# Kernel tuning notes

Hardware: AMD Instinct MI355X
Metric: run time of the kernel (lower is better)

The kernel has to match this reference:

```python
"""Hybrid decoder layer stack: parallel MoBA block-sparse attention and differential attention branches
merged by per-channel sigmoid gates, a squared-ReLU MLP channel mixer, sandwich RMSNorm around every
sub-layer, and gated per-layer input embeddings.

Inputs:  x (BATCH, SEQ, D_MODEL) float32 residual stream; p (DEPTH, BATCH, SEQ, 256) float32 per-layer inputs;
         per-layer parameters stacked along a leading DEPTH axis.
Output:  (BATCH, SEQ, D_MODEL) residual stream after DEPTH layers.
"""
import math
import jax, jax.numpy as jnp
from jax import lax
import numpy as np

D_MODEL = 2048
BATCH = 2
SEQ = 16384
DEPTH = 1

HEAD_DIM = 128
MOBA_HEADS = D_MODEL // (2 * HEAD_DIM)
MOBA_BLOCK = 256
MOBA_TOPK = 3
MOBA_Q_CHUNK = 64
DIFF_HEADS = D_MODEL // (4 * HEAD_DIM)
DIFF_V_DIM = 2 * HEAD_DIM
DIFF_Q_BLOCK = 128
ROT_DIM = HEAD_DIM // 4
ROPE_THETA = 500000.0
D_FF = 4 * D_MODEL
PLE_DIM = 256
NORM_EPS = 1e-6
MOBA_WIDTH = MOBA_HEADS * HEAD_DIM
DIFF_QK_WIDTH = DIFF_HEADS * 2 * HEAD_DIM
DIFF_V_WIDTH = DIFF_HEADS * DIFF_V_DIM
IN_WIDTH = 3 * MOBA_WIDTH + 2 * DIFF_QK_WIDTH + DIFF_V_WIDTH + 2 * D_MODEL


F32 = jnp.float32


def rmsnorm(x, g):
    xf = x.astype(F32)
    y = xf * lax.rsqrt(jnp.mean(xf * xf, axis=-1, keepdims=True) + NORM_EPS)
    return (y * g.astype(F32)).astype(x.dtype)


def partial_rope(x, pos_f):
    half = ROT_DIM // 2
    inv_freq = 1.0 / (ROPE_THETA ** (jnp.arange(half, dtype=F32) * 2.0 / ROT_DIM))
    ang = pos_f[:, None] * inv_freq[None, :]
    cos, sin = jnp.cos(ang), jnp.sin(ang)
    xf = x.astype(F32)
    x1 = xf[..., :half]
    x2 = xf[..., half:ROT_DIM]
    out = jnp.concatenate([x1 * cos - x2 * sin, x2 * cos + x1 * sin, xf[..., ROT_DIM:]], axis=-1)
    return out.astype(x.dtype)


def moba_attention(q, k, v):
    B, H, S, Dh = q.shape
    nb = -(-S // MOBA_BLOCK)
    topk = min(MOBA_TOPK, nb)
    pad = nb * MOBA_BLOCK - S
    k_p = jnp.pad(k, ((0, 0), (0, 0), (0, pad), (0, 0)))
    v_p = jnp.pad(v, ((0, 0), (0, 0), (0, pad), (0, 0)))
    k_blk = k_p.reshape(B, H, nb, MOBA_BLOCK, Dh)
    v_blk = v_p.reshape(B, H, nb, MOBA_BLOCK, Dh)
    k_mean = jnp.mean(k_blk.astype(F32), axis=3)
    nc = S // MOBA_Q_CHUNK
    q_ch = jnp.moveaxis(q.reshape(B, H, nc, MOBA_Q_CHUNK, Dh), 2, 0)
    bi = jnp.arange(B)[:, None, None, None]
    hi = jnp.arange(H)[None, :, None, None]
    blk_ids = jnp.arange(nb)
    scale = Dh ** -0.5

    def chunk(args):
        ci, qc = args
        q_start = ci * MOBA_Q_CHUNK
        cur = q_start // MOBA_BLOCK
        gate = jnp.einsum('bhqd,bhnd->bhqn', qc.astype(F32), k_mean)
        gate = jnp.where(blk_ids < cur, gate, -jnp.inf)
        _, idx = lax.top_k(gate, topk)
        valid = idx < cur
        k_sel = k_blk[bi, hi, idx]
        v_sel = v_blk[bi, hi, idx]
        s_sel = jnp.einsum('bhqd,bhqjkd->bhqjk', qc, k_sel).astype(F32) * scale
        s_sel = jnp.where(valid[..., None], s_sel, -jnp.inf)
        s_sel = s_sel.reshape(B, H, MOBA_Q_CHUNK, topk * MOBA_BLOCK)
        own0 = cur * MOBA_BLOCK
        k_own = lax.dynamic_slice_in_dim(k_p, own0, MOBA_BLOCK, axis=2)
        v_own = lax.dynamic_slice_in_dim(v_p, own0, MOBA_BLOCK, axis=2)
        s_own = jnp.einsum('bhqd,bhkd->bhqk', qc, k_own).astype(F32) * scale
        q_pos = q_start + jnp.arange(MOBA_Q_CHUNK)
        k_pos = own0 + jnp.arange(MOBA_BLOCK)
        s_own = jnp.where(k_pos[None, :] <= q_pos[:, None], s_own, -jnp.inf)
        probs = jax.nn.softmax(jnp.concatenate([s_sel, s_own], axis=-1), axis=-1).astype(v.dtype)
        p_sel = probs[..., :topk * MOBA_BLOCK].reshape(B, H, MOBA_Q_CHUNK, topk, MOBA_BLOCK)
        p_own = probs[..., topk * MOBA_BLOCK:]
        return (jnp.einsum('bhqjk,bhqjkd->bhqd', p_sel, v_sel)
                + jnp.einsum('bhqk,bhkd->bhqd', p_own, v_own))

    out = lax.map(chunk, (jnp.arange(nc), q_ch))
    return jnp.moveaxis(out, 0, 2).reshape(B, H, S, Dh)


def diff_attention(q, k, v, lam, sub_g, lambda_init):
    B, H, _, S, Dh = q.shape
    nq = S // DIFF_Q_BLOCK
    q_bl = jnp.moveaxis(q.reshape(B, H, 2, nq, DIFF_Q_BLOCK, Dh), 3, 0)
    k_pos = jnp.arange(S)
    scale = Dh ** -0.5

    def block(args):
        bidx, qb = args
        s = jnp.einsum('bhcqd,bhckd->bhcqk', qb, k).astype(F32) * scale
        q_pos = bidx * DIFF_Q_BLOCK + jnp.arange(DIFF_Q_BLOCK)
        s = jnp.where(k_pos[None, :] <= q_pos[:, None], s, -jnp.inf)
        pr = jax.nn.softmax(s, axis=-1)
        attn = (pr[:, :, 0] - lam * pr[:, :, 1]).astype(v.dtype)
        return jnp.einsum('bhqk,bhkd->bhqd', attn, v)

    out = lax.map(block, (jnp.arange(nq), q_bl))
    out = jnp.moveaxis(out, 0, 2).reshape(B, H, S, DIFF_V_DIM)
    return (rmsnorm(out, sub_g) * (1.0 - lambda_init)).astype(v.dtype)


def setup_inputs(seed: int = 0) -> dict:
    key = jax.random.key(seed)
    ks = jax.random.split(key, 24)
    n = lambda k_, shape, s: jax.random.normal(k_, shape, F32) * s
    gain = lambda k_, dim: 1.0 + 0.02 * jax.random.normal(k_, (DEPTH, dim), F32)
    return {
        "x": n(ks[0], (BATCH, SEQ, D_MODEL), 1.0),
        "p": n(ks[1], (DEPTH, BATCH, SEQ, PLE_DIM), 1.0),
        "w_in": n(ks[2], (DEPTH, D_MODEL, IN_WIDTH), D_MODEL ** -0.5),
        "w_br_moba": n(ks[3], (DEPTH, MOBA_WIDTH, D_MODEL), MOBA_WIDTH ** -0.5),
        "w_br_diff": n(ks[4], (DEPTH, DIFF_V_WIDTH, D_MODEL), DIFF_V_WIDTH ** -0.5),
        "w_out": n(ks[5], (DEPTH, D_MODEL, D_MODEL), D_MODEL ** -0.5),
        "lambda_q1": n(ks[6], (DEPTH, HEAD_DIM), 0.1),
        "lambda_k1": n(ks[7], (DEPTH, HEAD_DIM), 0.1),
        "lambda_q2": n(ks[8], (DEPTH, HEAD_DIM), 0.1),
        "lambda_k2": n(ks[9], (DEPTH, HEAD_DIM), 0.1),
        "diff_subln_g": gain(ks[10], DIFF_V_DIM),
        "g_mix_pre": gain(ks[11], D_MODEL),
        "g_mix_post": gain(ks[12], D_MODEL),
        "w_up": n(ks[13], (DEPTH, D_MODEL, D_FF), D_MODEL ** -0.5),
        "w_down": n(ks[14], (DEPTH, D_FF, D_MODEL), D_FF ** -0.5),
        "g_mlp_pre": gain(ks[15], D_MODEL),
        "g_mlp_post": gain(ks[16], D_MODEL),
        "w_ple_proj": n(ks[17], (DEPTH, PLE_DIM, D_MODEL), PLE_DIM ** -0.5),
        "w_ple_gate": n(ks[18], (DEPTH, D_MODEL, D_MODEL), D_MODEL ** -0.5),
        "g_ple_pre": gain(ks[19], D_MODEL),
        "g_ple_post": gain(ks[20], D_MODEL),
    }


def reference(x, p, w_in, w_br_moba, w_br_diff, w_out, lambda_q1, lambda_k1, lambda_q2, lambda_k2,
              diff_subln_g, g_mix_pre, g_mix_post, w_up, w_down, g_mlp_pre, g_mlp_post,
              w_ple_proj, w_ple_gate, g_ple_pre, g_ple_post):
    B, S, _ = x.shape
    pos_f = jnp.arange(S, dtype=F32)
    widths = [MOBA_WIDTH, MOBA_WIDTH, MOBA_WIDTH, DIFF_QK_WIDTH, DIFF_QK_WIDTH, DIFF_V_WIDTH, D_MODEL]
    split_points = [int(v) for v in np.cumsum(widths)]
    h = x
    for i in range(DEPTH):
        lambda_init = 0.8 - 0.6 * math.exp(-0.3 * i)
        u = rmsnorm(h, g_mix_pre[i])
        proj = u @ w_in[i]
        qa, ka, va, qb, kb, vb, ga, gb = jnp.split(proj, split_points, axis=-1)
        to_heads = lambda t: t.reshape(B, S, MOBA_HEADS, HEAD_DIM).transpose(0, 2, 1, 3)
        qa = partial_rope(to_heads(qa), pos_f)
        ka = partial_rope(to_heads(ka), pos_f)
        va = to_heads(va)
        oa = moba_attention(qa, ka, va)
        to_sub = lambda t: t.reshape(B, S, DIFF_HEADS, 2, HEAD_DIM).transpose(0, 2, 3, 1, 4)
        qb = partial_rope(to_sub(qb), pos_f)
        kb = partial_rope(to_sub(kb), pos_f)
        vb = vb.reshape(B, S, DIFF_HEADS, DIFF_V_DIM).transpose(0, 2, 1, 3)
        lam = (jnp.exp(jnp.sum(lambda_q1[i].astype(F32) * lambda_k1[i].astype(F32)))
               - jnp.exp(jnp.sum(lambda_q2[i].astype(F32) * lambda_k2[i].astype(F32)))
               + lambda_init)
        ob = diff_attention(qb, kb, vb, lam, diff_subln_g[i], lambda_init)
        ya = oa.transpose(0, 2, 1, 3).reshape(B, S, MOBA_WIDTH) @ w_br_moba[i]
        yb = ob.transpose(0, 2, 1, 3).reshape(B, S, DIFF_V_WIDTH) @ w_br_diff[i]
        mixed = jax.nn.sigmoid(ga) * ya + jax.nn.sigmoid(gb) * yb
        h = h + rmsnorm(mixed @ w_out[i], g_mix_post[i])
        u2 = rmsnorm(h, g_mlp_pre[i])
        ff = jnp.square(jax.nn.relu(u2 @ w_up[i])) @ w_down[i]
        h = h + rmsnorm(ff, g_mlp_post[i])
        gate = jax.nn.sigmoid(rmsnorm(h, g_ple_pre[i]) @ w_ple_gate[i])
        e = (p[i] @ w_ple_proj[i]) * gate
        h = h + rmsnorm(e, g_ple_post[i])
    return h
```

## Files before the change

### kernel.hip

```cpp
#include <hip/hip_runtime.h>
#include <hip/hip_bf16.h>
#include <cstdio>
#include <cstdint>
#include <cmath>
namespace pg8 {
#define PG8_LAS __attribute__((address_space(3)))
typedef unsigned short bf16_t;
typedef short bf16x8 __attribute__((ext_vector_type(8)));
typedef float f32x4 __attribute__((ext_vector_type(4)));
typedef unsigned u32x4 __attribute__((ext_vector_type(4)));
constexpr int BM = 256, BK = 64, HALF = 128, HTB = HALF * BK * 2  , STAGE_BYTES = 8 * HTB, NXCD = 8, WGM = 8;

__host__ __device__ __forceinline__ int lds_byte(int r, int c) { const int st = (r >> 4) * 2 + (c >> 5), rr = r & 15, cc = c & 31, ob = rr * 64 + cc * 2; return st * 1024 + (ob ^ (((ob >> 9) & 1) << 5)); }
__host__ __device__ __forceinline__ void stage_rc(int b, int& R, int& C) { const int st = b / 1024, sb = b % 1024, swz = sb ^ (((sb >> 9) & 1) << 5); R = (st >> 1) * 16 + swz / 64; C = (st & 1) * 32 + (swz % 64) / 2; }
__host__ __device__ __forceinline__ int perm32(int rho) { const int n = rho >> 4, i = rho & 15; return 8 * (i >> 2) + 4 * n + (i & 3); }

struct Unit { int pm, pn; };
struct Gemm { const bf16_t* A; const bf16_t* Bt; int M, N, K; };

struct StaticOrder {
    int nM, nN, nwg, G, c;
    __host__ __device__ void init(int M, int N, int G_, int c_) { nM = M / BM; nN = N / BM; nwg = nM * nN; G = G_; c = c_; }
    __host__ __device__ bool next(int i, Unit& u) const {
        const long L = (long)i * G + c; if (L >= nwg) return false;
// ... 476 lines not shown
namespace cg = cooperative_groups;

constexpr int NWAVES = 8;
#ifndef MK_ONE_LAUNCH
#define MK_ONE_LAUNCH 1
#endif
constexpr int BATCH = 2, SEQ = 16384, T = BATCH * SEQ, DM = 2048, INW = 10240, DFF = 8192, PLE = 256;
constexpr int NH8 = 8;
constexpr float NORM_EPS = 1e-6f;
constexpr float LAMBDA_INIT = 0.2f;
constexpr int NPHASE = 19;

constexpr size_t MiB = 1u << 20;
constexpr size_t WS_ROPE = 1 * MiB;
constexpr size_t WS_KMEAN = 3 * MiB;
constexpr size_t WS_CNT = 0, WS_NBLK = 8192, WS_TAB = 65536;
constexpr size_t WS_BAR = 131072, WS_BAR_BYTES = 16384;
constexpr size_t WS_SEL = 4 * MiB;
constexpr int LSTR = 65536 + SEQ;
constexpr size_t WS_ROWL = 986 * MiB, WS_DSTL = 992 * MiB;
constexpr size_t WS_STATS = 1000 * MiB;
constexpr size_t WS_TOP = 1008 * MiB;
constexpr size_t WS_WIN = 8 * MiB, WS_WA = 48 * MiB, WS_WB = 52 * MiB, WS_WOUT = 56 * MiB, WS_WUP = 64 * MiB, WS_WDN = 96 * MiB, WS_WPG = 128 * MiB, WS_WPP = 136 * MiB;
constexpr size_t WS_PB = 138 * MiB;
constexpr size_t WS_XN = 154 * MiB;
constexpr size_t WS_OB = 154 * MiB;
constexpr size_t WS_QKV = 282 * MiB;
constexpr size_t SEC_ELEMS = (size_t)T * 1024;
constexpr size_t WS_SG = 666 * MiB;
constexpr size_t WS_OA = 922 * MiB;
constexpr size_t WS_MIX = 282 * MiB;
constexpr size_t WS_HID = 282 * MiB;
constexpr size_t WS_G3 = 282 * MiB;
constexpr size_t WS_H2 = 554 * MiB;
constexpr size_t WS_XN3 = 410 * MiB;
constexpr size_t WS_Y = 794 * MiB;
constexpr size_t WS_END = 986 * MiB;
static_assert(WS_HID + (size_t)T * DFF * 2 <= WS_Y && WS_Y + (size_t)T * DM * 2 <= WS_OA && WS_OA + (size_t)T * 1024 * 2 == WS_END, "ws map");

constexpr int RING_BYTES = 131072, LDS_BYTES = 147456;

#define GAS __attribute__((address_space(1)))
#define LAS __attribute__((address_space(3)))
typedef unsigned short bf16;
typedef unsigned v4u __attribute__((ext_vector_type(4)));
typedef unsigned v2u __attribute__((ext_vector_type(2)));
typedef float f32x4 __attribute__((ext_vector_type(4)));
#define LDS_WAIT() asm volatile("s_waitcnt lgkmcnt(0)" ::: "memory")
__device__ __forceinline__ unsigned f2bf(float f) { unsigned u = __builtin_bit_cast(unsigned, f); return (u + 0x7fffu + ((u >> 16) & 1u)) >> 16; }
__device__ __forceinline__ unsigned pk2(float lo, float hi) { return f2bf(lo) | (f2bf(hi) << 16); }
__device__ __forceinline__ float bflo(unsigned w) { return __uint_as_float(w << 16); }
__device__ __forceinline__ float bfhi(unsigned w) { return __uint_as_float(w & 0xffff0000u); }
__device__ __forceinline__ float wave_sum(float v) {
#pragma unroll
    for (int o = 1; o < 64; o <<= 1) v += __shfl_xor(v, o);
    return v;
}
template <class Tv> __device__ __forceinline__ Tv ntload(const Tv* p) { return __builtin_nontemporal_load(p); }
template <class Tv> __device__ __forceinline__ void ntstore(Tv v, Tv* p) { __builtin_nontemporal_store(v, p); }
__device__ __forceinline__ float sigmoidf_(float x) { return __builtin_amdgcn_rcpf(1.0f + __expf(-x)); }

namespace pg8 {
template <int MODE> struct EpiT {
    static constexpr bool PERM = true, AFTER_DRAIN = false;
    bf16_t* O; int ldo; const bf16_t* G; int ldg;
    __device__ __forceinline__ void operator()(const f32x4 (&acc)[2][2][4][2], const Unit& u, int wr, int wc, int fr, int fq) const {
// ... 20 lines not shown
};
struct EpiGate2 {
    static constexpr bool PERM = true, AFTER_DRAIN = false; static constexpr int MID_T = 16;
    bf16_t* O; const bf16_t* SGp;
    __device__ __forceinline__ void mid(f32x4 (&acc)[2][2][4][2], const Unit& u, int wr, int wc, int fr, int fq) const {
        int row0 = u.pm * BM + wr * 64 + fr; const int col0 = u.pn * BM + wc * 32 + 8 * fq;
        asm volatile("" : "+v"(row0));
        const bf16_t* gp = SGp + (size_t)row0 * 4096 + col0;
#pragma unroll
        for (int ai = 0; ai < 2; ++ai)
#pragma unroll
            for (int m = 0; m < 4; ++m) { const int ro = (ai * HALF + m * 16) * 4096;
#pragma unroll
                for (int bj = 0; bj < 2; ++bj) { const u32x4 a = *(const u32x4*)(gp + ro + bj * HALF), b = *(const u32x4*)(gp + ro + bj * HALF + 2048);
                    f32x4& v0 = acc[ai][bj][m][0]; f32x4& v1 = acc[ai][bj][m][1];
                    v0[0] *= bflo(a.x) * __builtin_amdgcn_rcpf(bflo(b.x)); v0[1] *= bfhi(a.x) * __builtin_amdgcn_rcpf(bfhi(b.x)); v0[2] *= bflo(a.y) * __builtin_amdgcn_rcpf(bflo(b.y)); v0[3] *= bfhi(a.y) * __builtin_amdgcn_rcpf(bfhi(b.y));
                    v1[0] *= bflo(a.z) * __builtin_amdgcn_rcpf(bflo(b.z)); v1[1] *= bfhi(a.z) * __builtin_amdgcn_rcpf(bfhi(b.z)); v1[2] *= bflo(a.w) * __builtin_amdgcn_rcpf(bflo(b.w)); v1[3] *= bfhi(a.w) * __builtin_amdgcn_rcpf(bfhi(b.w)); }
                if (m == 3) asm volatile("" ::: "memory"); }
    }
    __device__ __forceinline__ void operator()(const f32x4 (&acc)[2][2][4][2], const Unit& u, int wr, int wc, int fr, int fq) const {
        int row0 = u.pm * BM + wr * 64 + fr; const int col0 = u.pn * BM + wc * 32 + 8 * fq;
        asm volatile("" : "+v"(row0));
        const bf16_t* gp = SGp + (size_t)row0 * 4096 + 2048 + col0; bf16_t* op = O + (size_t)row0 * 2048 + col0;
#pragma unroll
        for (int ai = 0; ai < 2; ++ai)
#pragma unroll
            for (int m = 0; m < 4; ++m) { const int rr = ai * HALF + m * 16;
#pragma unroll
                for (int bj = 0; bj < 2; ++bj) { const u32x4 b = *(const u32x4*)(gp + rr * 4096 + bj * HALF); const f32x4 v0 = acc[ai][bj][m][0], v1 = acc[ai][bj][m][1];
                    u32x4 w; w.x = cvt_pk_bf16(v0[0] * bflo(b.x), v0[1] * bfhi(b.x)); w.y = cvt_pk_bf16(v0[2] * bflo(b.y), v0[3] * bfhi(b.y)); w.z = cvt_pk_bf16(v1[0] * bflo(b.z), v1[1] * bfhi(b.z)); w.w = cvt_pk_bf16(v1[2] * bflo(b.w), v1[3] * bfhi(b.w));
                    *(u32x4*)(op + rr * 2048 + bj * HALF) = w; } }
    }
};
struct EpiPle {
    static constexpr bool PERM = true, AFTER_DRAIN = false; static constexpr int MID_T = 32;
    bf16_t* O; bf16_t* Gp;
    __device__ __forceinline__ void mid(f32x4 (&acc)[2][2][4][2], const Unit& u, int wr, int wc, int fr, int fq) const {
        int row0 = u.pm * BM + wr * 64 + fr; const int col0 = u.pn * BM + wc * 32 + 8 * fq;
        asm volatile("" : "+v"(row0));
        bf16_t* gp = Gp + (size_t)row0 * 2048 + col0;
#pragma unroll
        for (int ai = 0; ai < 2; ++ai)
#pragma unroll
            for (int m = 0; m < 4; ++m) { const int rr = ai * HALF + m * 16;
#pragma unroll
                for (int bj = 0; bj < 2; ++bj) { f32x4& v0 = acc[ai][bj][m][0]; f32x4& v1 = acc[ai][bj][m][1];
                    u32x4 w; w.x = cvt_pk_bf16(sigmoidf_(v0[0]), sigmoidf_(v0[1])); w.y = cvt_pk_bf16(sigmoidf_(v0[2]), sigmoidf_(v0[3])); w.z = cvt_pk_bf16(sigmoidf_(v1[0]), sigmoidf_(v1[1])); w.w = cvt_pk_bf16(sigmoidf_(v1[2]), sigmoidf_(v1[3]));
                    *(u32x4*)(gp + rr * 2048 + bj * HALF) = w; v0 = (f32x4){0.f, 0.f, 0.f, 0.f}; v1 = (f32x4){0.f, 0.f, 0.f, 0.f}; } }
    }
    __device__ __forceinline__ void operator()(const f32x4 (&acc)[2][2][4][2], const Unit& u, int wr, int wc, int fr, int fq) const {
        int row0 = u.pm * BM + wr * 64 + fr; const int col0 = u.pn * BM + wc * 32 + 8 * fq;
        asm volatile("" : "+v"(row0));
        const bf16_t* gp = Gp + (size_t)row0 * 2048 + col0; bf16_t* op = O + (size_t)row0 * 2048 + col0;
#pragma unroll
        for (int ai = 0; ai < 2; ++ai)
#pragma unroll
            for (int m = 0; m < 4; ++m) { const int rr = ai * HALF + m * 16;
#pragma unroll
                for (int bj = 0; bj < 2; ++bj) { const u32x4 b = *(const u32x4*)(gp + rr * 2048 + bj * HALF); const f32x4 v0 = acc[ai][bj][m][0], v1 = acc[ai][bj][m][1];
                    u32x4 w; w.x = cvt_pk_bf16(v0[0] * bflo(b.x), v0[1] * bfhi(b.x)); w.y = cvt_pk_bf16(v0[2] * bflo(b.y), v0[3] * bfhi(b.y)); w.z = cvt_pk_bf16(v1[0] * bflo(b.z), v1[1] * bfhi(b.z)); w.w = cvt_pk_bf16(v1[2] * bflo(b.w), v1[3] * bfhi(b.w));
                    *(u32x4*)(op + rr * 2048 + bj * HALF) = w; } }
    }
};
struct EpiInProj {
    static constexpr bool PERM = false, AFTER_DRAIN = false;
    bf16_t* QKV; bf16_t* SG; const float* rope; float* km;
    __device__ __forceinline__ void operator()(const f32x4 (&acc)[2][2][4][2], const Unit& u, int wr, int wc, int fr, int fq) const {
        typedef unsigned u32x2 __attribute__((ext_vector_type(2)));
        const int pn = u.pn, row0 = u.pm * BM + wr * 64 + fr;
        if (pn < 24) {
            const int sec = pn >> 2; const bool rot = (sec != 2) && (sec != 5) && (wc == 0);
            const int b = (u.pm * BM) / SEQ;
            f32x4 ks[2][2] = {{(f32x4){0.f, 0.f, 0.f, 0.f}, (f32x4){0.f, 0.f, 0.f, 0.f}}, {(f32x4){0.f, 0.f, 0.f, 0.f}, (f32x4){0.f, 0.f, 0.f, 0.f}}};
#pragma unroll
            for (int ai = 0; ai < 2; ++ai)
#pragma unroll
                for (int m = 0; m < 4; ++m) { const int r = row0 + ai * HALF + m * 16, pos = r - b * SEQ;
                    f32x4 cs = (f32x4){1.f, 1.f, 1.f, 1.f}, sn = (f32x4){0.f, 0.f, 0.f, 0.f};
                    if (rot) { cs = *(const f32x4*)(rope + (size_t)pos * 32 + 4 * fq); sn = *(const f32x4*)(rope + (size_t)pos * 32 + 16 + 4 * fq); }
#pragma unroll
// ... 69 lines not shown
}

__device__ __forceinline__ void xcd_barrier(const XcdBarrier& b) {
    asm volatile("s_waitcnt vmcnt(0)" ::: "memory");
    __syncthreads();
    if (threadIdx.x == 0) {
        unsigned* bar = b.bar;
        __builtin_amdgcn_s_waitcnt(0);
        unsigned nloc = b.st[0], nx = b.st[1];
        if (nloc == 0u) { xcd_barrier_complete(bar, b.x, nloc, nx); b.st[0] = nloc; b.st[1] = nx; }
        const unsigned old = xb_add(&bar[XB_XSUB(b.x)], 1u);
        const unsigned gen = old / nloc;
        if (old + 1u == (gen + 1u) * nloc) {
            __builtin_amdgcn_fence(__ATOMIC_RELEASE, "agent");
            asm volatile("s_waitcnt vmcnt(0)" ::: "memory");
            const unsigned og = xb_add(&bar[XB_TOP], 1u);
            const unsigned tg = og / nx;
            if (og + 1u == (tg + 1u) * nx) xb_add(&bar[XB_TOPGEN], 1u);
            else XB_SPIN(xb_ld(&bar[XB_TOPGEN]) == tg, bar);
            __builtin_amdgcn_fence(__ATOMIC_ACQUIRE, "agent");
            xb_add(&bar[XB_XGEN(b.x)], 1u);
            asm volatile("s_waitcnt vmcnt(0)" ::: "memory");
        } else {
            XB_SPIN(xb_ld(&bar[XB_XGEN(b.x)]) == gen, bar);
            __builtin_amdgcn_fence(__ATOMIC_ACQUIRE, "agent");
            asm volatile("s_waitcnt vmcnt(0)" ::: "memory");
        }
    }
    __syncthreads();
}

struct Args { const float* in[21]; float* out; unsigned char* ws; int ph_lo, ph_hi, coop, pad; };

__device__ __forceinline__ void p0_transpose_item(const float* W, int K, int N, bf16* WT, LAS float* scr, int item, int lane, int ldt = 0) {
    if (ldt == 0) ldt = K;
    const int nblk = N / 64, kb = item / nblk, nb = item % nblk, k0 = 64 * kb, n0 = 64 * nb;
    const int lr = lane >> 4, lc = (lane & 15) * 4;
    f32x4 v[16];
#pragma unroll
    for (int i = 0; i < 16; ++i) v[i] = ntload((const f32x4*)(W + (size_t)(k0 + 4 * i + lr) * N + n0 + lc));
#pragma unroll
    for (int i = 0; i < 16; ++i) { LAS float* d = scr + (4 * i + lr) * 65 + lc; d[0] = v[i].x; d[1] = v[i].y; d[2] = v[i].z; d[3] = v[i].w; }
    LDS_WAIT(); asm volatile("" ::: "memory");
    const int c = lane & 7;
#pragma unroll
    for (int j = 0; j < 8; ++j) { const int n = (lane >> 3) + 8 * j; const LAS float* sp = scr + (8 * c) * 65 + n;
        v4u o; o.x = pk2(sp[0 * 65], sp[1 * 65]); o.y = pk2(sp[2 * 65], sp[3 * 65]); o.z = pk2(sp[4 * 65], sp[5 * 65]); o.w = pk2(sp[6 * 65], sp[7 * 65]);
        *(GAS v4u*)(WT + (size_t)(n0 + n) * ldt + k0 + 8 * c) = o; }
    LDS_WAIT(); asm volatile("" ::: "memory");
}
__device__ __forceinline__ void rms_rows2_to_bf16(const float* xrow0, const float* xrow1, const float* g, bf16* orow0, bf16* orow1, int lane) {
    f32x4 v[2][8];
#pragma unroll
    for (int j = 0; j < 4; ++j) { const float* p0 = xrow0 + j * 512 + lane * 8; const float* p1 = xrow1 + j * 512 + lane * 8;
        v[0][2 * j] = ntload((const f32x4*)p0); v[0][2 * j + 1] = ntload((const f32x4*)(p0 + 4)); v[1][2 * j] = ntload((const f32x4*)p1); v[1][2 * j + 1] = ntload((const f32x4*)(p1 + 4)); }
#pragma unroll
    for (int k = 0; k < 2; ++k) { float s = 0.f; bf16* orow = k ? orow1 : orow0;
#pragma unroll
        for (int j = 0; j < 8; ++j) s += (v[k][j].x * v[k][j].x + v[k][j].y * v[k][j].y) + (v[k][j].z * v[k][j].z + v[k][j].w * v[k][j].w);
        const float rstd = 1.0f / sqrtf(wave_sum(s) * (1.f / DM) + NORM_EPS);
#pragma unroll
        for (int j = 0; j < 4; ++j) { const float* gp = g + j * 512 + lane * 8; const f32x4 g0 = *(const f32x4*)gp, g1 = *(const f32x4*)(gp + 4); const f32x4 a = v[k][2 * j] * rstd * g0, b = v[k][2 * j + 1] * rstd * g1;
            v4u o; o.x = pk2(a.x, a.y); o.y = pk2(a.z, a.w); o.z = pk2(b.x, b.y); o.w = pk2(b.z, b.w); *(v4u*)(orow + j * 512 + lane * 8) = o; } }
}
template <bool BASE_BF, bool OUT_BF>
__device__ __forceinline__ void row_pass(const bf16* Y, const void* basev, const float* gA, void* outv, const float* gB, bf16* xn, int gw, int NGW, int lane, int ldx = DM, const float* pin = nullptr) {
    const float* base = (const float*)basev; const bf16* baseb = (const bf16*)basev; float* outh = (float*)outv; bf16* outb = (bf16*)outv;
    for (int row0 = gw; row0 < T; row0 += 2 * NGW) {
        f32x4 h[2][8]; v4u yw[2][4];
#pragma unroll
        for (int k = 0; k < 2; ++k)
#pragma unroll
            for (int j = 0; j < 4; ++j) { const size_t off = (size_t)(row0 + k * NGW) * DM + j * 512 + lane * 8; yw[k][j] = ntload((const v4u*)(Y + off));
                if constexpr (BASE_BF) { const v4u bw = ntload((const v4u*)(baseb + off)); h[k][2 * j] = (f32x4){bflo(bw.x), bfhi(bw.x), bflo(bw.y), bfhi(bw.y)}; h[k][2 * j + 1] = (f32x4){bflo(bw.z), bfhi(bw.z), bflo(bw.w), bfhi(bw.w)}; }
                else { h[k][2 * j] = ntload((const f32x4*)(base + off)); h[k][2 * j + 1] = ntload((const f32x4*)(base + off + 4)); } }
#pragma unroll
        for (int k = 0; k < 2; ++k) { const int row = row0 + k * NGW;
            f32x4 y[8]; float s = 0.f;
#pragma unroll
            for (int j = 0; j < 4; ++j) { const v4u w = yw[k][j]; y[2 * j] = (f32x4){bflo(w.x), bfhi(w.x), bflo(w.y), bfhi(w.y)}; y[2 * j + 1] = (f32x4){bflo(w.z), bfhi(w.z), bflo(w.w), bfhi(w.w)}; }
#pragma unroll
            for (int j = 0; j < 8; ++j) s += (y[j].x * y[j].x + y[j].y * y[j].y) + (y[j].z * y[j].z + y[j].w * y[j].w);
            const float r1 = 1.0f / sqrtf(wave_sum(s) * (1.f / DM) + NORM_EPS); float s2 = 0.f;
#pragma unroll
            for (int j = 0; j < 4; ++j) { const int c = j * 512 + lane * 8; const f32x4 g0 = *(const f32x4*)(gA + c), g1 = *(const f32x4*)(gA + c + 4);
                h[k][2 * j] = h[k][2 * j] + y[2 * j] * r1 * g0; h[k][2 * j + 1] = h[k][2 * j + 1] + y[2 * j + 1] * r1 * g1;
                if constexpr (OUT_BF) { const f32x4 a = h[k][2 * j], b = h[k][2 * j + 1]; v4u o; o.x = pk2(a.x, a.y); o.y = pk2(a.z, a.w); o.z = pk2(b.x, b.y); o.w = pk2(b.z, b.w); ntstore(o, (v4u*)(outb + (size_t)row * DM + c)); }
                else { ntstore(h[k][2 * j], (f32x4*)(outh + (size_t)row * DM + c)); ntstore(h[k][2 * j + 1], (f32x4*)(outh + (size_t)row * DM + c + 4)); } }
            if (xn) {
#pragma unroll
                for (int j = 0; j < 8; ++j) s2 += (h[k][j].x * h[k][j].x + h[k][j].y * h[k][j].y) + (h[k][j].z * h[k][j].z + h[k][j].w * h[k][j].w);
                const float r2 = 1.0f / sqrtf(wave_sum(s2) * (1.f / DM) + NORM_EPS);
#pragma unroll
                for (int j = 0; j < 4; ++j) { const int c = j * 512 + lane * 8; const f32x4 g0 = *(const f32x4*)(gB + c), g1 = *(const f32x4*)(gB + c + 4); const f32x4 a = h[k][2 * j] * r2 * g0, b = h[k][2 * j + 1] * r2 * g1;
                    v4u o; o.x = pk2(a.x, a.y); o.y = pk2(a.z, a.w); o.z = pk2(b.x, b.y); o.w = pk2(b.z, b.w); *(v4u*)(xn + (size_t)row * ldx + c) = o; }
                if (pin) { const f32x4 pv = *(const f32x4*)(pin + (size_t)row * PLE + lane * 4); v2u o; o.x = pk2(pv.x, pv.y); o.y = pk2(pv.z, pv.w); *(v2u*)(xn + (size_t)row * ldx + DM + lane * 4) = o; }
            }
        }
    }
}

typedef swa::BlockRef<swa::bf16, swa::bf16> ABlock;
__device__ __forceinline__ ABlock attn_ref(int head, int qb, unsigned char* ws, float* dout) {
    const swa::bf16* QKVs = (const swa::bf16*)(ws + WS_QKV); ABlock r;
    const int b = head >> 4, hd = (head >> 2) & 3, c = (head >> 1) & 1, j = head & 1; const int sh = b * NH8 + hd * 2 + c, vh = b * NH8 + hd * 2 + j;
    r.Q = QKVs + 3 * SEC_ELEMS + ((size_t)sh * SEQ + (size_t)qb * 256) * 128; r.K = QKVs + 4 * SEC_ELEMS + (size_t)sh * SEQ * 128; r.V = QKVs + 5 * SEC_ELEMS + (size_t)vh * SEQ * 128;
    r.O = (swa::bf16*)dout + ((size_t)b * SEQ + (size_t)qb * 256) * 4096 + hd * 512 + c * 256 + j * 128;
    r.ldo = 4096; r.rows = nullptr; r.dst = nullptr; r.stat = nullptr; r.P0 = qb * 256;
    return r;
}
constexpr int MOBA_PER = 320, MOBA_ITEMS = 16 * MOBA_PER;
__device__ __forceinline__ bool moba_valid(int L, const int* nblk) { const int bh = L / MOBA_PER, k = L - bh * MOBA_PER; return k >= 256 || k < nblk[bh]; }
__device__ __forceinline__ int moba_next(int L, int G, const int* nblk) { do { L += G; } while (L < MOBA_ITEMS && !moba_valid(L, nblk)); return L; }
__device__ __forceinline__ ABlock moba_ref(int L, unsigned char* ws, float* dout) {
    const swa::bf16* QKVs = (const swa::bf16*)(ws + WS_QKV); ABlock r;
    const int bh = L / MOBA_PER, k = L - bh * MOBA_PER; int j, lp, p0;
    if (k < 256) { const int2 t = ((const int2*)(ws + WS_TAB))[bh * 256 + k]; j = t.x; lp = t.y; p0 = 256; } else { j = k - 256; lp = 65536 + j * 256; p0 = 0; }
    r.Q = QKVs + (size_t)bh * SEQ * 128; r.K = QKVs + 1 * SEC_ELEMS + ((size_t)bh * SEQ + (size_t)j * 256) * 128; r.V = QKVs + 2 * SEC_ELEMS + ((size_t)bh * SEQ + (size_t)j * 256) * 128;
    r.O = (swa::bf16*)dout; r.ldo = 128; r.rows = (const int*)(ws + WS_ROWL) + (size_t)bh * LSTR + lp; r.dst = (const int*)(ws + WS_DSTL) + (size_t)bh * LSTR + lp; r.stat = (float*)(ws + WS_STATS); r.P0 = p0;
    return r;
}

__global__ void __launch_bounds__(NWAVES * 64, 2) mk_fwd(Args args) {
    extern __shared__ __attribute__((aligned(16))) unsigned char lds[];
    LAS unsigned char* L = (LAS unsigned char*)lds;
    const int tid = threadIdx.x, lane = tid & 63, wave = __builtin_amdgcn_readfirstlane(tid >> 6);
    const int G = gridDim.x, bx = blockIdx.x;
    const int vcu = (G % 8 == 0) ? (bx % 8) * (G / 8) + bx / 8 : bx;
    const int gw = vcu * NWAVES + wave, NGW = G * NWAVES;
    unsigned char* ws = args.ws;
// ... 9 lines not shown
#define Wpp_t ((bf16*)(ws + WS_WPP))
#define XN ((bf16*)(ws + WS_XN))
#define PB ((bf16*)(ws + WS_PB))
#define QKV ((bf16*)(ws + WS_QKV))
#define SG ((bf16*)(ws + WS_SG))
#define OAB ((bf16*)(ws + WS_XN))
#define MIX ((bf16*)(ws + WS_MIX))
#define HID ((bf16*)(ws + WS_HID))
#define G3 ((bf16*)(ws + WS_G3))
#define Y ((bf16*)(ws + WS_Y))
#define rope ((float*)(ws + WS_ROPE))
#define kmean ((float*)(ws + WS_KMEAN))
#define out (args.out)
    const int lo = args.ph_lo, hi = args.ph_hi;
#define IN(k) (lo <= (k) && (k) < hi)
#define SEAM(k) do { if (IN(k) && IN((k) + 1)) { if (args.coop) { if (args.pad == 0x5eed) { asm volatile("s_waitcnt vmcnt(0) lgkmcnt(0)" ::: "memory"); cg::this_grid().sync(); }     \
        xcd_barrier(xbar); } } } while (0)
    volatile LAS unsigned* bst = (volatile LAS unsigned*)(L + LDS_BYTES - 64);
    if (tid < 2) bst[tid] = 0u;
    __syncthreads();
    XcdBarrier xbar; xbar.bar = (unsigned*)(ws + WS_BAR); xbar.x = 0; xbar.st = bst;
    if (args.coop) xbar = xcd_barrier_post((unsigned*)(ws + WS_BAR), bst);

    if (IN(0)) {
        LAS float* scr = (LAS float*)(L + wave * 16896);
        constexpr int I_IN = (DM / 64) * (INW / 64), I_BR = (1024 / 64) * (DM / 64), I_OUT = (DM / 64) * (DM / 64), I_UP = (DM / 64) * (DFF / 64), I_DN = (DFF / 64) * (DM / 64), I_PP = (PLE / 64) * (DM / 64);
        constexpr int NITEMS = I_IN + 2 * I_BR + I_OUT + I_UP + I_DN + I_OUT + I_PP;
        for (int it = gw; it < NITEMS; it += NGW) {
            int r = it;
            if (r < I_IN) { p0_transpose_item(args.in[2], DM, INW, Win_t, scr, r, lane); continue; } r -= I_IN;
            if (r < I_BR) { p0_transpose_item(args.in[3], 1024, DM, Wa_t, scr, r, lane, 2048); continue; } r -= I_BR;
            if (r < I_BR) { p0_transpose_item(args.in[4], 1024, DM, Wa_t + 1024, scr, r, lane, 2048); continue; } r -= I_BR;
            if (r < I_OUT) { p0_transpose_item(args.in[5], DM, DM, Wout_t, scr, r, lane); continue; } r -= I_OUT;
            if (r < I_UP) { p0_transpose_item(args.in[13], DM, DFF, Wup_t, scr, r, lane); continue; } r -= I_UP;
            if (r < I_DN) { p0_transpose_item(args.in[14], DFF, DM, Wdn_t, scr, r, lane); continue; } r -= I_DN;
            if (r < I_OUT) { p0_transpose_item(args.in[18], DM, DM, Wpg_t, scr, r, lane, DM + PLE); continue; } r -= I_OUT;
            p0_transpose_item(args.in[17], PLE, DM, Wpg_t + DM, scr, r, lane, DM + PLE);
        }
        for (int m = gw; m < T; m += 2 * NGW) rms_rows2_to_bf16(x_in + (size_t)m * DM, x_in + (size_t)(m + NGW) * DM, args.in[11], XN + (size_t)m * DM, XN + (size_t)(m + NGW) * DM, lane);
        if (bx == 0) { for (int i = tid; i < 16 * 64 + 16; i += 512) { if (i < 1024) ((int*)(ws + WS_CNT))[i] = 0; else ((int*)(ws + WS_NBLK))[i - 1024] = 0; } }
        for (int i = bx * 512 + tid; i < 16 * 64 * 128; i += G * 512) kmean[i] = 0.f;
        for (int i = bx * 512 + tid; i < SEQ * 16; i += G * 512) { const int pos = i >> 4, k = i & 15;
            double fr_ = 1.0; for (int j_ = 0; j_ < k; ++j_) fr_ *= 0.4403666026717805;
            const float angf = (float)pos * (float)fr_; const double a = (double)angf;
            const double TWO_PI = 6.283185307179586476925286766559; double q = __builtin_rint(a / TWO_PI); double r = a - q * TWO_PI;
            const double r2 = r * r; double sn = 1.0, cs = 1.0;
            sn = 1.0 - r2 / (22.0 * 23.0); sn = 1.0 - r2 / (20.0 * 21.0) * sn; sn = 1.0 - r2 / (18.0 * 19.0) * sn; sn = 1.0 - r2 / (16.0 * 17.0) * sn; sn = 1.0 - r2 / (14.0 * 15.0) * sn; sn = 1.0 - r2 / (12.0 * 13.0) * sn;
            sn = 1.0 - r2 / (10.0 * 11.0) * sn; sn = 1.0 - r2 / (8.0 * 9.0) * sn; sn = 1.0 - r2 / (6.0 * 7.0) * sn; sn = 1.0 - r2 / (4.0 * 5.0) * sn; sn = 1.0 - r2 / (2.0 * 3.0) * sn; sn = r * sn;
            cs = 1.0 - r2 / (21.0 * 22.0); cs = 1.0 - r2 / (19.0 * 20.0) * cs; cs = 1.0 - r2 / (17.0 * 18.0) * cs; cs = 1.0 - r2 / (15.0 * 16.0) * cs; cs = 1.0 - r2 / (13.0 * 14.0) * cs; cs = 1.0 - r2 / (11.0 * 12.0) * cs;
            cs = 1.0 - r2 / (9.0 * 10.0) * cs; cs = 1.0 - r2 / (7.0 * 8.0) * cs; cs = 1.0 - r2 / (5.0 * 6.0) * cs; cs = 1.0 - r2 / (3.0 * 4.0) * cs; cs = 1.0 - r2 / (1.0 * 2.0) * cs;
            rope[(size_t)pos * 32 + k] = (float)cs; rope[(size_t)pos * 32 + 16 + k] = (float)sn; }
    }
    SEAM(0);
    if (IN(1)) {
        pg8::Gemm g{XN, Win_t, T, INW, DM}; pg8::StaticOrder S; S.init(T, INW, G, bx);
        pg8::EpiInProj E{QKV, SG, (const float*)rope, kmean};
        pg8::gemm_phase<pg8::EpiInProj, pg8::StaticOrder, true, true>(L, g, S, E);
    }
    SEAM(1);
    if (IN(3)) {
        char* Kl = (char*)lds;
        const int lane_ = tid & 63, r32 = lane_ & 31, hi = lane_ >> 5;
        const int sr = tid >> 4, sc = (tid & 15) * 8, kws = KSWZ(sr, sc * 2);
        int bh_loaded = -1;
        for (int u = vcu; u < 16 * 64; u += G) {
            const int bh = u & 15, qb = u >> 4;
            if (bh != bh_loaded) {
                __syncthreads();
#pragma unroll
// ... 142 lines not shown
                    const float ss = wave_sum((d.x * d.x + d.y * d.y) + (d.z * d.z + d.w * d.w));
                    const float r = (1.0f - LAMBDA_INIT) / sqrtf(ss * (1.f / 256.f) + NORM_EPS);
                    v2u o; o.x = pk2(d.x * r * gg.x, d.y * r * gg.y); o.y = pk2(d.z * r * gg.z, d.w * r * gg.w);
                    *(v2u*)(OAB + tt[k] * 2048 + 1024 + hd * 256 + lane * 4) = o; } }
        }
    }
    SEAM(7);
    if (IN(8) && !fuse_dc) {
        float lam;
        { const float* q1 = args.in[6]; const float* k1 = args.in[7]; const float* q2 = args.in[8]; const float* k2 = args.in[9];
          const float s1 = wave_sum(q1[lane] * k1[lane] + q1[lane + 64] * k1[lane + 64]), s2 = wave_sum(q2[lane] * k2[lane] + q2[lane + 64] * k2[lane + 64]);
          lam = __expf(s1) - __expf(s2) + LAMBDA_INIT; }
        const bf16* AD = (const bf16*)out; const float* sg = args.in[10];
        const f32x4 gg = *(const f32x4*)(sg + lane * 4);
        for (int u0 = gw; u0 < T * 4; u0 += 4 * NGW) {
            v2u w0[4], w1[4];
#pragma unroll
            for (int k = 0; k < 4; ++k) { const int u = u0 + k * NGW, t = u >> 2, hd = u & 3; const bf16* a = AD + (size_t)t * 4096 + hd * 512 + lane * 4; w0[k] = ntload((const v2u*)a); w1[k] = ntload((const v2u*)(a + 256)); }
#pragma unroll
            for (int k = 0; k < 4; ++k) { const int u = u0 + k * NGW, t = u >> 2, hd = u & 3;
                f32x4 d; d.x = bflo(w0[k].x) - lam * bflo(w1[k].x); d.y = bfhi(w0[k].x) - lam * bfhi(w1[k].x); d.z = bflo(w0[k].y) - lam * bflo(w1[k].y); d.w = bfhi(w0[k].y) - lam * bfhi(w1[k].y);
                const float ss = wave_sum((d.x * d.x + d.y * d.y) + (d.z * d.z + d.w * d.w));
                const float r = (1.0f - LAMBDA_INIT) / sqrtf(ss * (1.f / 256.f) + NORM_EPS);
                v2u o; o.x = pk2(d.x * r * gg.x, d.y * r * gg.y); o.y = pk2(d.z * r * gg.z, d.w * r * gg.w);
                *(v2u*)(OAB + (size_t)t * 2048 + 1024 + hd * 256 + lane * 4) = o; } }
    }
    if (!fuse_dc) SEAM(8);
    if (IN(9)) { pg8::Gemm g{OAB, Wa_t, T, DM, 2048}; pg8::StaticOrder S; S.init(T, DM, G, bx); pg8::EpiGate2 E{MIX, SG};
        pg8::gemm_phase<pg8::EpiGate2, pg8::StaticOrder, true, true, true>(L, g, S, E); }
    SEAM(9);
    if (IN(11)) { pg8::Gemm g{MIX, Wout_t, T, DM, DM}; pg8::StaticOrder S; S.init(T, DM, G, bx); pg8::EpiT<0> E{Y, DM, nullptr, 0};
        pg8::gemm_phase<pg8::EpiT<0>, pg8::StaticOrder, true, true>(L, g, S, E); }
    SEAM(11);
    if (IN(12)) row_pass<false, true>(Y, x_in, args.in[12], out, args.in[15], XN, gw, NGW, lane);
    SEAM(12);
    if (IN(13)) { pg8::Gemm g{XN, Wup_t, T, DFF, DM}; pg8::StaticOrder S; S.init(T, DFF, G, bx); pg8::EpiT<1> E{HID, DFF, nullptr, 0};
        pg8::gemm_phase<pg8::EpiT<1>, pg8::StaticOrder, true, true>(L, g, S, E); }
    SEAM(13);
    if (IN(14)) { pg8::Gemm g{HID, Wdn_t, T, DM, DFF}; pg8::StaticOrder S; S.init(T, DM, G, bx); pg8::EpiT<0> E{Y, DM, nullptr, 0};
        pg8::gemm_phase<pg8::EpiT<0>, pg8::StaticOrder, true, true>(L, g, S, E); }
    SEAM(14);
    if (IN(15)) row_pass<true, true>(Y, out, args.in[16], ws + WS_H2, args.in[19], (bf16*)(ws + WS_XN3), gw, NGW, lane, DM + PLE, p_in);
    SEAM(15);
    if (IN(16)) { pg8::Gemm g{(bf16*)(ws + WS_XN3), Wpg_t, T, DM, DM + PLE}; pg8::StaticOrder S; S.init(T, DM, G, bx); pg8::EpiPle E{Y, G3};
        pg8::gemm_phase<pg8::EpiPle, pg8::StaticOrder, true, true, true>(L, g, S, E); }
    SEAM(17);
    if (IN(18)) row_pass<true, false>(Y, ws + WS_H2, args.in[20], out, nullptr, nullptr, gw, NGW, lane);
#undef IN
#undef SEAM
#undef x_in
#undef p_in
#undef Win_t
#undef Wa_t
#undef Wb_t
#undef Wout_t
#undef Wup_t
#undef Wdn_t
#undef Wpg_t
#undef Wpp_t
#undef XN
#undef PB
#undef QKV
#undef SG
#undef OAB
#undef MIX
#undef HID
#undef G3
#undef Y
#undef rope
#undef kmean
#undef out
}

extern "C" void kernel_launch(void* const* d_in, const int* in_sizes, int n_in, void* d_out, int out_size, void* d_ws, size_t ws_size, hipStream_t stream) {
    static int grid = 0;
    if (grid == 0) {
        if (n_in != 21 || out_size != T * DM || ws_size < WS_TOP) { fprintf(stderr, "kernel_launch: unexpected shapes n_in %d out %d ws %zu\n", n_in, out_size, ws_size); grid = -1; return; }
        int dev = 0, cus = 0, per_cu = 0;
        (void)hipGetDevice(&dev); (void)hipDeviceGetAttribute(&cus, hipDeviceAttributeMultiprocessorCount, dev);
        if (hipFuncSetAttribute((const void*)mk_fwd, hipFuncAttributeMaxDynamicSharedMemorySize, LDS_BYTES) != hipSuccess) { fprintf(stderr, "kernel_launch: hipFuncSetAttribute failed\n"); grid = -1; return; }
// ... 21 lines not shown
```

Baseline: 7.568 ms.

## Fold RMSNorm gains into weights and apply row scales in GEMM epilogues

The pre-MLP and pre-PLE RMSNorm gains are folded into the transposed up-projection and PLE gate weights during the weight preparation phase. The row passes now write only the un-normalized residual stream in bf16 plus a per-row inverse-RMS scale, and the GEMM epilogues multiply by that scale before the squared ReLU or the sigmoid. This removes the separate normalized-activation buffers (XN, H2), which cuts one bf16 activation write and read per sub-layer. The GEMMs now consume the residual in bf16 directly, which changes rounding slightly.

```diff
diff --git a/kernel.hip b/kernel.hip
--- a/kernel.hip
+++ b/kernel.hip
@@ -532,6 +532,7 @@
 constexpr size_t WS_MIX = 282 * MiB;
 constexpr size_t WS_HID = 282 * MiB;
 constexpr size_t WS_G3 = 282 * MiB;
+constexpr size_t WS_RS2 = 138 * MiB, WS_RS3 = 139 * MiB;
 constexpr size_t WS_H2 = 554 * MiB;
 constexpr size_t WS_XN3 = 410 * MiB;
 constexpr size_t WS_Y = 794 * MiB;
@@ -618,9 +619,26 @@
                     *(u32x4*)(op + rr * 2048 + bj * HALF) = w; } }
     }
 };
+struct EpiUp {
+    static constexpr bool PERM = true, AFTER_DRAIN = false;
+    bf16_t* O; int ldo; const float* rs;
+    __device__ __forceinline__ void operator()(const f32x4 (&acc)[2][2][4][2], const Unit& u, int wr, int wc, int fr, int fq) const {
+        const int row0 = u.pm * BM + wr * 64 + fr, col0 = u.pn * BM + wc * 32 + 8 * fq;
+#pragma unroll
+        for (int ai = 0; ai < 2; ++ai)
+#pragma unroll
+            for (int m = 0; m < 4; ++m) { const size_t r = (size_t)(row0 + ai * HALF + m * 16); const float sc = rs[r];
+#pragma unroll
+                for (int bj = 0; bj < 2; ++bj) { f32x4 v0 = acc[ai][bj][m][0] * sc, v1 = acc[ai][bj][m][1] * sc; const int c = col0 + bj * HALF;
+#pragma unroll
+                    for (int e = 0; e < 4; ++e) { const float a = fmaxf(v0[e], 0.f), b = fmaxf(v1[e], 0.f); v0[e] = a * a; v1[e] = b * b; }
+                    u32x4 w; w.x = cvt_pk_bf16(v0[0], v0[1]); w.y = cvt_pk_bf16(v0[2], v0[3]); w.z = cvt_pk_bf16(v1[0], v1[1]); w.w = cvt_pk_bf16(v1[2], v1[3]);
+                    *(u32x4*)(O + r * ldo + c) = w; } }
+    }
+};
 struct EpiPle {
     static constexpr bool PERM = true, AFTER_DRAIN = false; static constexpr int MID_T = 32;
-    bf16_t* O; bf16_t* Gp;
+    bf16_t* O; bf16_t* Gp; const float* rs;
     __device__ __forceinline__ void mid(f32x4 (&acc)[2][2][4][2], const Unit& u, int wr, int wc, int fr, int fq) const {
         int row0 = u.pm * BM + wr * 64 + fr; const int col0 = u.pn * BM + wc * 32 + 8 * fq;
         asm volatile("" : "+v"(row0));
@@ -628,10 +646,10 @@
 #pragma unroll
         for (int ai = 0; ai < 2; ++ai)
 #pragma unroll
-            for (int m = 0; m < 4; ++m) { const int rr = ai * HALF + m * 16;
+            for (int m = 0; m < 4; ++m) { const int rr = ai * HALF + m * 16; const float sc = rs[row0 + rr];
 #pragma unroll
                 for (int bj = 0; bj < 2; ++bj) { f32x4& v0 = acc[ai][bj][m][0]; f32x4& v1 = acc[ai][bj][m][1];
-                    u32x4 w; w.x = cvt_pk_bf16(sigmoidf_(v0[0]), sigmoidf_(v0[1])); w.y = cvt_pk_bf16(sigmoidf_(v0[2]), sigmoidf_(v0[3])); w.z = cvt_pk_bf16(sigmoidf_(v1[0]), sigmoidf_(v1[1])); w.w = cvt_pk_bf16(sigmoidf_(v1[2]), sigmoidf_(v1[3]));
+                    u32x4 w; w.x = cvt_pk_bf16(sigmoidf_(v0[0] * sc), sigmoidf_(v0[1] * sc)); w.y = cvt_pk_bf16(sigmoidf_(v0[2] * sc), sigmoidf_(v0[3] * sc)); w.z = cvt_pk_bf16(sigmoidf_(v1[0] * sc), sigmoidf_(v1[1] * sc)); w.w = cvt_pk_bf16(sigmoidf_(v1[2] * sc), sigmoidf_(v1[3] * sc));
                     *(u32x4*)(gp + rr * 2048 + bj * HALF) = w; v0 = (f32x4){0.f, 0.f, 0.f, 0.f}; v1 = (f32x4){0.f, 0.f, 0.f, 0.f}; } }
     }
     __device__ __forceinline__ void operator()(const f32x4 (&acc)[2][2][4][2], const Unit& u, int wr, int wc, int fr, int fq) const {
@@ -767,7 +785,7 @@
 
 struct Args { const float* in[21]; float* out; unsigned char* ws; int ph_lo, ph_hi, coop, pad; };
 
-__device__ __forceinline__ void p0_transpose_item(const float* W, int K, int N, bf16* WT, LAS float* scr, int item, int lane, int ldt = 0) {
+__device__ __forceinline__ void p0_transpose_item(const float* W, int K, int N, bf16* WT, LAS float* scr, int item, int lane, int ldt = 0, const float* gk = nullptr) {
     if (ldt == 0) ldt = K;
     const int nblk = N / 64, kb = item / nblk, nb = item % nblk, k0 = 64 * kb, n0 = 64 * nb;
     const int lr = lane >> 4, lc = (lane & 15) * 4;
@@ -775,7 +793,7 @@
 #pragma unroll
     for (int i = 0; i < 16; ++i) v[i] = ntload((const f32x4*)(W + (size_t)(k0 + 4 * i + lr) * N + n0 + lc));
 #pragma unroll
-    for (int i = 0; i < 16; ++i) { LAS float* d = scr + (4 * i + lr) * 65 + lc; d[0] = v[i].x; d[1] = v[i].y; d[2] = v[i].z; d[3] = v[i].w; }
+    for (int i = 0; i < 16; ++i) { LAS float* d = scr + (4 * i + lr) * 65 + lc; const float gs = gk ? gk[k0 + 4 * i + lr] : 1.0f; d[0] = v[i].x * gs; d[1] = v[i].y * gs; d[2] = v[i].z * gs; d[3] = v[i].w * gs; }
     LDS_WAIT(); asm volatile("" ::: "memory");
     const int c = lane & 7;
 #pragma unroll
@@ -799,18 +817,18 @@
             v4u o; o.x = pk2(a.x, a.y); o.y = pk2(a.z, a.w); o.z = pk2(b.x, b.y); o.w = pk2(b.z, b.w); *(v4u*)(orow + j * 512 + lane * 8) = o; } }
 }
 template <bool BASE_BF, bool OUT_BF>
-__device__ __forceinline__ void row_pass(const bf16* Y, const void* basev, const float* gA, void* outv, const float* gB, bf16* xn, int gw, int NGW, int lane, int ldx = DM, const float* pin = nullptr) {
+__device__ __forceinline__ void row_pass(const bf16* Y, const void* basev, int ldb, const float* gA, void* outv, int ldo, float* rs, const float* pin, int gw, int NGW, int lane) {
     const float* base = (const float*)basev; const bf16* baseb = (const bf16*)basev; float* outh = (float*)outv; bf16* outb = (bf16*)outv;
     for (int row0 = gw; row0 < T; row0 += 2 * NGW) {
         f32x4 h[2][8]; v4u yw[2][4];
 #pragma unroll
         for (int k = 0; k < 2; ++k)
 #pragma unroll
-            for (int j = 0; j < 4; ++j) { const size_t off = (size_t)(row0 + k * NGW) * DM + j * 512 + lane * 8; yw[k][j] = ntload((const v4u*)(Y + off));
-                if constexpr (BASE_BF) { const v4u bw = ntload((const v4u*)(baseb + off)); h[k][2 * j] = (f32x4){bflo(bw.x), bfhi(bw.x), bflo(bw.y), bfhi(bw.y)}; h[k][2 * j + 1] = (f32x4){bflo(bw.z), bfhi(bw.z), bflo(bw.w), bfhi(bw.w)}; }
-                else { h[k][2 * j] = ntload((const f32x4*)(base + off)); h[k][2 * j + 1] = ntload((const f32x4*)(base + off + 4)); } }
-#pragma unroll
-        for (int k = 0; k < 2; ++k) { const int row = row0 + k * NGW;
+            for (int j = 0; j < 4; ++j) { const size_t row = (size_t)(row0 + k * NGW); const int c = j * 512 + lane * 8; yw[k][j] = ntload((const v4u*)(Y + row * DM + c));
+                if constexpr (BASE_BF) { const v4u bw = ntload((const v4u*)(baseb + row * ldb + c)); h[k][2 * j] = (f32x4){bflo(bw.x), bfhi(bw.x), bflo(bw.y), bfhi(bw.y)}; h[k][2 * j + 1] = (f32x4){bflo(bw.z), bfhi(bw.z), bflo(bw.w), bfhi(bw.w)}; }
+                else { h[k][2 * j] = ntload((const f32x4*)(base + row * ldb + c)); h[k][2 * j + 1] = ntload((const f32x4*)(base + row * ldb + c + 4)); } }
+#pragma unroll
+        for (int k = 0; k < 2; ++k) { const size_t row = (size_t)(row0 + k * NGW);
             f32x4 y[8]; float s = 0.f;
 #pragma unroll
             for (int j = 0; j < 4; ++j) { const v4u w = yw[k][j]; y[2 * j] = (f32x4){bflo(w.x), bfhi(w.x), bflo(w.y), bfhi(w.y)}; y[2 * j + 1] = (f32x4){bflo(w.z), bfhi(w.z), bflo(w.w), bfhi(w.w)}; }
@@ -820,17 +838,15 @@
 #pragma unroll
             for (int j = 0; j < 4; ++j) { const int c = j * 512 + lane * 8; const f32x4 g0 = *(const f32x4*)(gA + c), g1 = *(const f32x4*)(gA + c + 4);
                 h[k][2 * j] = h[k][2 * j] + y[2 * j] * r1 * g0; h[k][2 * j + 1] = h[k][2 * j + 1] + y[2 * j + 1] * r1 * g1;
-                if constexpr (OUT_BF) { const f32x4 a = h[k][2 * j], b = h[k][2 * j + 1]; v4u o; o.x = pk2(a.x, a.y); o.y = pk2(a.z, a.w); o.z = pk2(b.x, b.y); o.w = pk2(b.z, b.w); ntstore(o, (v4u*)(outb + (size_t)row * DM + c)); }
-                else { ntstore(h[k][2 * j], (f32x4*)(outh + (size_t)row * DM + c)); ntstore(h[k][2 * j + 1], (f32x4*)(outh + (size_t)row * DM + c + 4)); } }
-            if (xn) {
+                if constexpr (OUT_BF) { const f32x4 a = h[k][2 * j], b = h[k][2 * j + 1]; v4u o; o.x = pk2(a.x, a.y); o.y = pk2(a.z, a.w); o.z = pk2(b.x, b.y); o.w = pk2(b.z, b.w); ntstore(o, (v4u*)(outb + row * ldo + c)); }
+                else { ntstore(h[k][2 * j], (f32x4*)(outh + row * ldo + c)); ntstore(h[k][2 * j + 1], (f32x4*)(outh + row * ldo + c + 4)); } }
+            if (rs) {
 #pragma unroll
                 for (int j = 0; j < 8; ++j) s2 += (h[k][j].x * h[k][j].x + h[k][j].y * h[k][j].y) + (h[k][j].z * h[k][j].z + h[k][j].w * h[k][j].w);
                 const float r2 = 1.0f / sqrtf(wave_sum(s2) * (1.f / DM) + NORM_EPS);
-#pragma unroll
-                for (int j = 0; j < 4; ++j) { const int c = j * 512 + lane * 8; const f32x4 g0 = *(const f32x4*)(gB + c), g1 = *(const f32x4*)(gB + c + 4); const f32x4 a = h[k][2 * j] * r2 * g0, b = h[k][2 * j + 1] * r2 * g1;
-                    v4u o; o.x = pk2(a.x, a.y); o.y = pk2(a.z, a.w); o.z = pk2(b.x, b.y); o.w = pk2(b.z, b.w); *(v4u*)(xn + (size_t)row * ldx + c) = o; }
-                if (pin) { const f32x4 pv = *(const f32x4*)(pin + (size_t)row * PLE + lane * 4); v2u o; o.x = pk2(pv.x, pv.y); o.y = pk2(pv.z, pv.w); *(v2u*)(xn + (size_t)row * ldx + DM + lane * 4) = o; }
+                if (lane == 0) rs[row] = r2;
             }
+            if (OUT_BF && pin) { const f32x4 pv = *(const f32x4*)(pin + row * PLE + lane * 4); v2u o; o.x = pk2(pv.x, pv.y); o.y = pk2(pv.z, pv.w); *(v2u*)(outb + row * ldo + DM + lane * 4) = o; }
         }
     }
 }
@@ -906,9 +922,9 @@
             if (r < I_BR) { p0_transpose_item(args.in[3], 1024, DM, Wa_t, scr, r, lane, 2048); continue; } r -= I_BR;
             if (r < I_BR) { p0_transpose_item(args.in[4], 1024, DM, Wa_t + 1024, scr, r, lane, 2048); continue; } r -= I_BR;
             if (r < I_OUT) { p0_transpose_item(args.in[5], DM, DM, Wout_t, scr, r, lane); continue; } r -= I_OUT;
-            if (r < I_UP) { p0_transpose_item(args.in[13], DM, DFF, Wup_t, scr, r, lane); continue; } r -= I_UP;
+            if (r < I_UP) { p0_transpose_item(args.in[13], DM, DFF, Wup_t, scr, r, lane, 0, args.in[15]); continue; } r -= I_UP;
             if (r < I_DN) { p0_transpose_item(args.in[14], DFF, DM, Wdn_t, scr, r, lane); continue; } r -= I_DN;
-            if (r < I_OUT) { p0_transpose_item(args.in[18], DM, DM, Wpg_t, scr, r, lane, DM + PLE); continue; } r -= I_OUT;
+            if (r < I_OUT) { p0_transpose_item(args.in[18], DM, DM, Wpg_t, scr, r, lane, DM + PLE, args.in[19]); continue; } r -= I_OUT;
             p0_transpose_item(args.in[17], PLE, DM, Wpg_t + DM, scr, r, lane, DM + PLE);
         }
         for (int m = gw; m < T; m += 2 * NGW) rms_rows2_to_bf16(x_in + (size_t)m * DM, x_in + (size_t)(m + NGW) * DM, args.in[11], XN + (size_t)m * DM, XN + (size_t)(m + NGW) * DM, lane);
@@ -1117,20 +1133,20 @@
     if (IN(11)) { pg8::Gemm g{MIX, Wout_t, T, DM, DM}; pg8::StaticOrder S; S.init(T, DM, G, bx); pg8::EpiT<0> E{Y, DM, nullptr, 0};
         pg8::gemm_phase<pg8::EpiT<0>, pg8::StaticOrder, true, true>(L, g, S, E); }
     SEAM(11);
-    if (IN(12)) row_pass<false, true>(Y, x_in, args.in[12], out, args.in[15], XN, gw, NGW, lane);
+    if (IN(12)) row_pass<false, true>(Y, x_in, DM, args.in[12], out, DM, (float*)(ws + WS_RS2), nullptr, gw, NGW, lane);
     SEAM(12);
-    if (IN(13)) { pg8::Gemm g{XN, Wup_t, T, DFF, DM}; pg8::StaticOrder S; S.init(T, DFF, G, bx); pg8::EpiT<1> E{HID, DFF, nullptr, 0};
-        pg8::gemm_phase<pg8::EpiT<1>, pg8::StaticOrder, true, true>(L, g, S, E); }
+    if (IN(13)) { pg8::Gemm g{(const bf16*)out, Wup_t, T, DFF, DM}; pg8::StaticOrder S; S.init(T, DFF, G, bx); pg8::EpiUp E{HID, DFF, (const float*)(ws + WS_RS2)};
+        pg8::gemm_phase<pg8::EpiUp, pg8::StaticOrder, true, true>(L, g, S, E); }
     SEAM(13);
     if (IN(14)) { pg8::Gemm g{HID, Wdn_t, T, DM, DFF}; pg8::StaticOrder S; S.init(T, DM, G, bx); pg8::EpiT<0> E{Y, DM, nullptr, 0};
         pg8::gemm_phase<pg8::EpiT<0>, pg8::StaticOrder, true, true>(L, g, S, E); }
     SEAM(14);
-    if (IN(15)) row_pass<true, true>(Y, out, args.in[16], ws + WS_H2, args.in[19], (bf16*)(ws + WS_XN3), gw, NGW, lane, DM + PLE, p_in);
+    if (IN(15)) row_pass<true, true>(Y, out, DM, args.in[16], ws + WS_XN3, DM + PLE, (float*)(ws + WS_RS3), p_in, gw, NGW, lane);
     SEAM(15);
-    if (IN(16)) { pg8::Gemm g{(bf16*)(ws + WS_XN3), Wpg_t, T, DM, DM + PLE}; pg8::StaticOrder S; S.init(T, DM, G, bx); pg8::EpiPle E{Y, G3};
+    if (IN(16)) { pg8::Gemm g{(bf16*)(ws + WS_XN3), Wpg_t, T, DM, DM + PLE}; pg8::StaticOrder S; S.init(T, DM, G, bx); pg8::EpiPle E{Y, G3, (const float*)(ws + WS_RS3)};
         pg8::gemm_phase<pg8::EpiPle, pg8::StaticOrder, true, true, true>(L, g, S, E); }
     SEAM(17);
-    if (IN(18)) row_pass<true, false>(Y, ws + WS_H2, args.in[20], out, nullptr, nullptr, gw, NGW, lane);
+    if (IN(18)) row_pass<true, false>(Y, ws + WS_XN3, DM + PLE, args.in[20], out, DM, nullptr, nullptr, gw, NGW, lane);
 #undef IN
 #undef SEAM
 #undef x_in
```

Result: no change. 7.487 ms (-1.1%).
